# Kernel tuning notes

Hardware: AMD Instinct MI355X
Metric: run time of the kernel (lower is better)

The kernel has to match this reference:

```python
import math
import jax, jax.numpy as jnp
from jax import lax
import numpy as np

D_MODEL = 1024
BATCH = 32
SEQ = 2048
DEPTH = 4

CTX_LEN = 256
GRID_W = 64
CHUNK = 128

ML_HEADS = 4
ML_DH = 64
ML_W = ML_HEADS * ML_DH
ML_CONV = 3

DA_HEADS = 4
DA_DQK = 64
DA_DV = 2 * DA_DQK
DA_W = DA_HEADS * DA_DV

SG_GROUPS = 4
SG_W = 256
SG_DG = SG_W // SG_GROUPS

D_MIX = ML_W + DA_W + SG_W
ROPE_BASE = 10000.0
LN_EPS = 1e-5
DEEPNORM_ALPHA = (2 * DEPTH) ** 0.25
DEEPNORM_BETA = (8 * DEPTH) ** -0.25

COL_SPLIT = (('ml_qk', 2 * ML_W), ('ml_v', ML_W), ('ml_o', ML_W), ('ml_z', ML_W),
             ('ml_gates', 4 * ML_HEADS), ('da_q', DA_W), ('da_k', DA_W), ('da_v', DA_W),
             ('da_z', DA_W), ('sg_u', SG_W), ('sg_v', SG_W), ('sg_z', SG_W))
D_IN = sum(w for _, w in COL_SPLIT)


F32 = jnp.float32


def layer_norm(x):
    xf = x.astype(F32)
    xc = xf - jnp.mean(xf, -1, keepdims=True)
    return xc * lax.rsqrt(jnp.mean(xc * xc, -1, keepdims=True) + LN_EPS)


def split_cols(p):
    out, off = {}, 0
    for name, w in COL_SPLIT:
        out[name] = p[..., off:off + w]
        off += w
    return out


def dwconv_centred(x, w, b):
    y = lax.conv_general_dilated(x, w[:, None, :].astype(x.dtype), window_strides=(1,),
                                 padding=[(ML_CONV // 2, ML_CONV // 2)],
                                 dimension_numbers=('NWC', 'WIO', 'NWC'),
                                 feature_group_count=x.shape[-1])
    return y + b


def mlstm_zero_state(batch):
    return (jnp.zeros((batch, ML_HEADS, ML_DH, ML_DH), F32),
            jnp.zeros((batch, ML_HEADS, ML_DH), F32),
            jnp.zeros((batch, ML_HEADS), F32))


def mlstm_chunkwise(q, k, v, log_i, log_f, state0, want_h):
    bsz, nh, length, dh = q.shape
    nc = length // CHUNK
    to_chunks = lambda t: t.astype(F32).reshape(bsz, nh, nc, CHUNK, *t.shape[3:])
    qc, kc, vc = to_chunks(q), to_chunks(k), to_chunks(v)
    ic, fc = to_chunks(log_i), to_chunks(log_f)
    b = jnp.cumsum(fc, axis=-1)
    b_end = b[..., -1]
    g = b_end[..., None] - b + ic
    m_loc = jnp.max(g, -1)
    w = jnp.exp(g - m_loc[..., None])
    c_loc = jnp.einsum('bhcs,bhcsv,bhcsk->bhcvk', w, vc, kc)
    n_loc = jnp.einsum('bhcs,bhcsk->bhck', w, kc)

    def step(carry, xs):
        c_st, n_st, m_st = carry
        cl, nl, ml, be = xs
        m_new = jnp.maximum(be + m_st, ml)
        a = jnp.exp(be + m_st - m_new)
        s = jnp.exp(ml - m_new)
        c_new = a[..., None, None] * c_st + s[..., None, None] * cl
        n_new = a[..., None] * n_st + s[..., None] * nl
        return (c_new, n_new, m_new), carry

    lead = lambda t: jnp.moveaxis(t, 2, 0)
    final, starts = lax.scan(step, state0, (lead(c_loc), lead(n_loc), lead(m_loc), lead(b_end)))
    if not want_h:
        return None, final
    c_prev, n_prev, m_prev = (jnp.moveaxis(t, 0, 2) for t in starts)
    a_log = b + m_prev[..., None]
    d_log = b[..., :, None] - b[..., None, :] + ic[..., None, :]
    mask = jnp.tril(jnp.ones((CHUNK, CHUNK), bool))
    d_log = jnp.where(mask, d_log, -jnp.inf)
    m_j = jnp.maximum(a_log, jnp.max(d_log, -1))
    w_inter = jnp.exp(a_log - m_j)
    s = jnp.einsum('bhcjd,bhcsd->bhcjs', qc, kc) * jnp.exp(d_log - m_j[..., None])
    num = (w_inter[..., None] * jnp.einsum('bhcvk,bhcjk->bhcjv', c_prev, qc)
           + jnp.einsum('bhcjs,bhcsv->bhcjv', s, vc))
    den = w_inter * jnp.einsum('bhck,bhcjk->bhcj', n_prev, qc) + jnp.sum(s, -1)
    h = num / jnp.maximum(jnp.abs(den), jnp.exp(-m_j))[..., None]
    return h.reshape(bsz, nh, length, dh), final


def mlstm_inputs(sp, conv_w, conv_b):
    bsz, length, _ = sp['ml_v'].shape
    qk = jax.nn.silu(dwconv_centred(sp['ml_qk'], conv_w, conv_b))
    heads = lambda t: t.reshape(bsz, length, ML_HEADS, ML_DH).transpose(0, 2, 1, 3)
    q = heads(qk[..., :ML_W])
    k = heads(qk[..., ML_W:]) * (ML_DH ** -0.5)
    v = heads(sp['ml_v'])
    gates = sp['ml_gates'].astype(F32).reshape(bsz, length, 4, ML_HEADS).transpose(2, 0, 3, 1)
    fwd = (gates[0], jax.nn.log_sigmoid(gates[1]))
    bwd = (gates[2], jax.nn.log_sigmoid(gates[3]))
    return q, k, v, fwd, bwd


def mlstm_bidir(q, k, v, fwd, bwd, state_f, state_b, want_h):
    flip = lambda t: jnp.flip(t, axis=2)
    h_f, fin_f = mlstm_chunkwise(q, k, v, fwd[0], fwd[1], state_f, want_h)
    h_b, fin_b = mlstm_chunkwise(flip(q), flip(k), flip(v), flip(bwd[0]), flip(bwd[1]), state_b, want_h)
    h = h_f + flip(h_b) if want_h else None
    return h, fin_f, fin_b


def mlstm_output(h, sp, norm_g):
    bsz, length, _ = sp['ml_o'].shape
    h = h.transpose(0, 2, 1, 3)
    o = jax.nn.sigmoid(sp['ml_o'].astype(F32)).reshape(bsz, length, ML_HEADS, ML_DH)
    y = layer_norm(o * h).reshape(bsz, length, ML_W) * norm_g
    return (y * jax.nn.silu(sp['ml_z'].astype(F32))).astype(sp['ml_z'].dtype)


def axial_rope_tables(n_tokens):
    n_rows = n_tokens // GRID_W
    row = jnp.repeat(jnp.arange(n_rows, dtype=F32), GRID_W)
    col = jnp.tile(jnp.arange(GRID_W, dtype=F32), n_rows)
    half = DA_DQK // 2
    inv = ROPE_BASE ** (-jnp.arange(0, half, 2, dtype=F32) / half)
    ang_r, ang_c = row[:, None] * inv, col[:, None] * inv
    ang = jnp.concatenate([ang_r, ang_r, ang_c, ang_c], -1)
    return jnp.cos(ang), jnp.sin(ang)


def rotate_half(t):
    t1, t2 = jnp.split(t, 2, -1)
    return jnp.concatenate([-t2, t1], -1)


def apply_axial_rope(t, cos, sin):
    tf = t.astype(F32)
    tr, tc = jnp.split(tf, 2, -1)
    rot = jnp.concatenate([rotate_half(tr), rotate_half(tc)], -1)
    return (tf * cos[None, :, None, None, :] + rot * sin[None, :, None, None, :]).astype(t.dtype)


def diff_attn_heads(sp):
    bsz, length, _ = sp['da_q'].shape
    q = sp['da_q'].reshape(bsz, length, DA_HEADS, 2, DA_DQK)
    k = sp['da_k'].reshape(bsz, length, DA_HEADS, 2, DA_DQK)
    v = sp['da_v'].reshape(bsz, length, DA_HEADS, DA_DV)
    return q, k, v


def diff_attn_core(q, k, v, lam):
    s = jnp.einsum('bqhcd,bkhcd->bhcqk', q, k, preferred_element_type=F32) * (DA_DQK ** -0.5)
    p = jax.nn.softmax(s, axis=-1)
    a = p[:, :, 0] - lam * p[:, :, 1]
    return jnp.einsum('bhqk,bkhv->bqhv', a.astype(v.dtype), v)


def diff_attn_blocked(q, k, v, lam):
    bsz, length = q.shape[:2]
    nb = length // CHUNK
    qb = jnp.moveaxis(q.reshape(bsz, nb, CHUNK, *q.shape[2:]), 1, 0)
    ob = lax.map(lambda qq: diff_attn_core(qq, k, v, lam), qb)
    return jnp.moveaxis(ob, 0, 1).reshape(bsz, length, DA_HEADS, DA_DV)


def diff_attn_output(o, sp, norm_g, lam_init):
    bsz, length = o.shape[:2]
    of = o.astype(F32)
    y = of * lax.rsqrt(jnp.mean(of * of, -1, keepdims=True) + LN_EPS) * norm_g * (1.0 - lam_init)
    return (y.reshape(bsz, length, DA_W) * jax.nn.silu(sp['da_z'].astype(F32))).astype(sp['da_z'].dtype)


def spatial_gating(sp, norm_g, norm_b, w_s, b_s):
    bsz, length, _ = sp['sg_u'].shape
    nc = length // CHUNK
    u = jax.nn.gelu(sp['sg_u'].astype(F32), approximate=False)
    v = layer_norm(jax.nn.gelu(sp['sg_v'].astype(F32), approximate=False)) * norm_g + norm_b
    vg = v.reshape(bsz, nc, CHUNK, SG_GROUPS, SG_DG)
    vs = jnp.einsum('gpq,bcqgd->bcpgd', w_s.astype(F32), vg) + b_s.T[:, :, None]
    y = u * vs.reshape(bsz, length, SG_W)
    return (y * jax.nn.silu(sp['sg_z'].astype(F32))).astype(sp['sg_z'].dtype)


def hybrid_layer(xl, xc, c, c_ctx, w_mod, b_mod, w_in, b_in, conv_w, conv_b, ml_g,
                 lq1, lk1, lq2, lk2, da_g, sg_g, sg_b, w_s, b_s, w_out, ln_g, ln_b,
                 lam_init, cos, sin, need_ctx_out):
    dt = xl.dtype
    shift, scale, gate = jnp.split(jax.nn.silu(c) @ w_mod + b_mod, 3, -1)
    shift_c, scale_c, gate_c = jnp.split(jax.nn.silu(c_ctx) @ w_mod + b_mod, 3, -1)
    hl = (layer_norm(xl) * (1.0 + scale[:, None]) + shift[:, None]).astype(dt)
    hc = (layer_norm(xc) * (1.0 + scale_c) + shift_c).astype(xc.dtype)
    pl = split_cols(hl @ w_in + b_in)
    pc = split_cols(hc @ w_in + b_in)

    q_l, k_l, v_l, fwd_l, bwd_l = mlstm_inputs(pl, conv_w, conv_b)
    q_c, k_c, v_c, fwd_c, bwd_c = mlstm_inputs(pc, conv_w, conv_b)
    zero = mlstm_zero_state(xc.shape[0])
    h_c, st_f, st_b = mlstm_bidir(q_c, k_c, v_c, fwd_c, bwd_c, zero, zero, need_ctx_out)
    h_l, _, _ = mlstm_bidir(q_l, k_l, v_l, fwd_l, bwd_l, st_f, st_b, True)
    ml_l = mlstm_output(h_l, pl, ml_g)

    lam = (jnp.exp(jnp.sum(lq1.astype(F32) * lk1.astype(F32)))
           - jnp.exp(jnp.sum(lq2.astype(F32) * lk2.astype(F32))) + lam_init)
    dq_l, dk_l, dv_l = diff_attn_heads(pl)
    dq_c, dk_c, dv_c = diff_attn_heads(pc)
    dq_l = apply_axial_rope(dq_l, cos, sin)
    dk_l = apply_axial_rope(dk_l, cos, sin)
    k_all = jnp.concatenate([dk_l, dk_c], axis=1)
    v_all = jnp.concatenate([dv_l, dv_c], axis=1)
    da_l = diff_attn_output(diff_attn_blocked(dq_l, k_all, v_all, lam), pl, da_g, lam_init)

    sg_l = spatial_gating(pl, sg_g, sg_b, w_s, b_s)

    y_l = jnp.concatenate([ml_l, da_l, sg_l], -1) @ w_out
    xl_new = (layer_norm(DEEPNORM_ALPHA * xl + gate[:, None] * y_l) * ln_g + ln_b).astype(dt)
    if not need_ctx_out:
        return xl_new, None
    ml_c = mlstm_output(h_c, pc, ml_g)
    da_c = diff_attn_output(diff_attn_core(dq_c, dk_c, dv_c, lam), pc, da_g, lam_init)
    sg_c = spatial_gating(pc, sg_g, sg_b, w_s, b_s)
    y_c = jnp.concatenate([ml_c, da_c, sg_c], -1) @ w_out
    xc_new = (layer_norm(DEEPNORM_ALPHA * xc + gate_c * y_c) * ln_g + ln_b).astype(xc.dtype)
    return xl_new, xc_new


def setup_inputs(seed: int = 0) -> dict:
    key = jax.random.key(seed)
    ks = jax.random.split(key, 24)
    nrm = lambda k, shape, s: s * jax.random.normal(k, shape, F32)
    off = 0
    for name, w in COL_SPLIT:
        if name == 'ml_gates':
            break
        off += w
    bias_off = np.zeros((D_IN,), np.float32)
    f_init = np.linspace(3.0, 6.0, ML_HEADS).astype(np.float32)
    bias_off[off + ML_HEADS:off + 2 * ML_HEADS] = f_init
    bias_off[off + 3 * ML_HEADS:off + 4 * ML_HEADS] = f_init
    return {
        'x': nrm(ks[0], (BATCH, SEQ, D_MODEL), 1.0),
        'c': nrm(ks[1], (BATCH, D_MODEL), 1.0),
# ... rest of the reference not shown
```

## Files before the change

### kernel.hip

```cpp
#include <hip/hip_runtime.h>
#include <hip/hip_cooperative_groups.h>
#include <cstdio>
#include <cstdint>
namespace cg = cooperative_groups;

constexpr int DM = 1024, NBATCH = 32, SEQ = 2048, CTXL = 256, DEPTH = 4;
constexpr int ML = NBATCH * SEQ, MCX = NBATCH * CTXL, MTOT = ML + MCX;
constexpr int NIN = 4352, NINR = 4112;
constexpr int C_MLQ = 0, C_MLK = 256, C_MLV = 512, C_MLO = 768, C_MLZ = 1024, C_DAQ = 1280, C_DAK = 1792, C_DAV = 2304, C_DAZ = 2816,
              C_SGU = 3328, C_SGV = 3584, C_SGZ = 3840, C_GATE = 4096;
constexpr float LN_EPS = 1e-5f;
constexpr float DN_ALPHA = 1.681792830507429f;
constexpr float QSCALE = 0.125f * 1.4426950408889634f;

template <int O> __device__ __forceinline__ float xshf(float v) {
    if constexpr (O < 32) { return __int_as_float(__builtin_amdgcn_ds_swizzle(__float_as_int(v), (O << 10) | 0x1f)); }
    else { const auto r = __builtin_amdgcn_permlane32_swap(__float_as_uint(v), __float_as_uint(v), false, false);
           return __uint_as_float((threadIdx.x & 32) ? r[0] : r[1]); }
}
__device__ __forceinline__ float lshf(float v, int src_lane) { return __int_as_float(__builtin_amdgcn_ds_bpermute(src_lane << 2, __float_as_int(v))); }
namespace pg8 {
#define PG8_LAS __attribute__((address_space(3)))
typedef unsigned short bf16_t;
typedef short bf16x8 __attribute__((ext_vector_type(8)));
typedef float f32x4 __attribute__((ext_vector_type(4)));
typedef unsigned u32x4 __attribute__((ext_vector_type(4)));
constexpr int BM = 256, BK = 64, HALF = 128, HTB = HALF * BK * 2  , STAGE_BYTES = 8 * HTB, NXCD = 8, WGM = 8;

__host__ __device__ __forceinline__ int lds_byte(int r, int c) { const int st = (r >> 4) * 2 + (c >> 5), rr = r & 15, cc = c & 31, ob = rr * 64 + cc * 2; return st * 1024 + (ob ^ (((ob >> 9) & 1) << 5)); }
__host__ __device__ __forceinline__ void stage_rc(int b, int& R, int& C) { const int st = b / 1024, sb = b % 1024, swz = sb ^ (((sb >> 9) & 1) << 5); R = (st >> 1) * 16 + swz / 64; C = (st & 1) * 32 + (swz % 64) / 2; }
__host__ __device__ __forceinline__ int perm32(int rho) { const int n = rho >> 4, i = rho & 15; return 8 * (i >> 2) + 4 * n + (i & 3); }

struct Unit { int pm, pn; };
struct Gemm { const bf16_t* A; const bf16_t* Bt; int M, N, K; };

struct StaticOrder {
    int nM, nN, nwg, G, c;
    __host__ __device__ void init(int M, int N, int G_, int c_) { nM = M / BM; nN = N / BM; nwg = nM * nN; G = G_; c = c_; }
    __host__ __device__ bool next(int i, Unit& u) const {
        const long L = (long)i * G + c; if (L >= nwg) return false;
        int wgid = (int)L; { const int q = nwg / NXCD, r = nwg % NXCD, xcd = wgid % NXCD, off = wgid / NXCD; wgid = (xcd < r ? xcd * (q + 1) : r * (q + 1) + (xcd - r) * q) + off; }
        const int nig = WGM * nN, gid = wgid / nig, fm = gid * WGM, gsz = (nM - fm) < WGM ? (nM - fm) : WGM;
        u.pm = fm + ((wgid % nig) % gsz); u.pn = (wgid % nig) / gsz; return true;
    }
    __device__ __forceinline__ void a_ready(const Unit&) const {}
    __device__ __forceinline__ void done(const Unit&) const {}
};
__device__ __forceinline__ unsigned cvt_pk_bf16(float lo, float hi) { unsigned r; asm volatile("v_cvt_pk_bf16_f32 %0, %1, %2" : "=v"(r) : "v"(lo), "v"(hi)); return r; }
typedef float f32x2 __attribute__((ext_vector_type(2)));
typedef float f32x2 __attribute__((ext_vector_type(2)));
struct EpiIn {
    static constexpr bool PERM = true, AFTER_DRAIN = false;
    bf16_t* P; float* GATES; const float* bias; const float* rope;
    __device__ __forceinline__ void operator()(const f32x4 (&acc)[2][2][4][2], const Unit& u, int wr, int wc, int fr, int fq) const {
        const int row0 = u.pm * BM + wr * 64 + fr, colt = u.pn * BM, col0 = colt + wc * 32 + 8 * fq;
        const bool is_lat = u.pm < (ML / BM);
        const int mode = (u.pn == 5 || u.pn == 6) ? 1 : ((u.pn == 7 || u.pn == 8) ? 2 : (u.pn == 16 ? 3 : 0));
        const bool do_rope = (mode == 1 || mode == 2) && is_lat;
        const float sgn = (fq < 2) ? -1.f : 1.f;
        f32x4 bv[2][2];
#pragma unroll
        for (int bj = 0; bj < 2; ++bj)
#pragma unroll
            for (int n = 0; n < 2; ++n) bv[bj][n] = *(const f32x4*)(bias + col0 + bj * HALF + 4 * n);
#pragma unroll
        for (int ai = 0; ai < 2; ++ai)
#pragma unroll
            for (int m = 0; m < 4; ++m) {
                const int row = row0 + ai * HALF + m * 16;
                const int t = row & (SEQ - 1);
                const int pidx = (wc & 1) ? 32 + (t & 63) : (t >> 6);
                const float* tab = rope + (pidx * 16 + 8 * (fq & 1)) * 2;
#pragma unroll
                for (int bj = 0; bj < 2; ++bj) {
                    f32x4 v0 = acc[ai][bj][m][0] + bv[bj][0], v1 = acc[ai][bj][m][1] + bv[bj][1];
                    if (mode == 1 || mode == 2) {
                        f32x4 p0, p1;
#pragma unroll
                        for (int e = 0; e < 4; ++e) { p0[e] = xshf<32>(v0[e]); p1[e] = xshf<32>(v1[e]); }
                        if (do_rope) {
                            const f32x4 t0 = *(const f32x4*)(tab), t1 = *(const f32x4*)(tab + 4), t2 = *(const f32x4*)(tab + 8), t3 = *(const f32x4*)(tab + 12);
                            v0[0] = v0[0] * t0[0] + sgn * p0[0] * t0[1]; v0[1] = v0[1] * t0[2] + sgn * p0[1] * t0[3];
                            v0[2] = v0[2] * t1[0] + sgn * p0[2] * t1[1]; v0[3] = v0[3] * t1[2] + sgn * p0[3] * t1[3];
                            v1[0] = v1[0] * t2[0] + sgn * p1[0] * t2[1]; v1[1] = v1[1] * t2[2] + sgn * p1[1] * t2[3];
                            v1[2] = v1[2] * t3[0] + sgn * p1[2] * t3[1]; v1[3] = v1[3] * t3[2] + sgn * p1[3] * t3[3];
                        }
                        if (mode == 1) { v0 = v0 * QSCALE; v1 = v1 * QSCALE; }
                    }
                    if (mode == 3) {
                        if (wc == 0 && bj == 0 && fq < 2) { float* gp = GATES + (size_t)row * 16 + 8 * fq; *(f32x4*)gp = v0; *(f32x4*)(gp + 4) = v1; }
                    } else {
                        u32x4 w; w.x = cvt_pk_bf16(v0[0], v0[1]); w.y = cvt_pk_bf16(v0[2], v0[3]); w.z = cvt_pk_bf16(v1[0], v1[1]); w.w = cvt_pk_bf16(v1[2], v1[3]);
                        __builtin_nontemporal_store(w, (u32x4*)(P + (size_t)row * NIN + col0 + bj * HALF));
                    }
                }
            }
    }
};
struct EpiOut {
    static constexpr bool PERM = false, AFTER_DRAIN = false;
    const float* src_lat; const float* src_ctx; float* dst_lat; float* dst_ctx; const float* gate;
    const float* stats; const float* lng; const float* lnb; int use_ln;
    __device__ __forceinline__ void operator()(const f32x4 (&acc)[2][2][4][2], const Unit& u, int wr, int wc, int fr, int fq) const {
        const int rowt = u.pm * BM; const bool is_lat = u.pm < (ML / BM);
        const int bidx = is_lat ? (rowt >> 11) : 32;
        const float* src = is_lat ? src_lat + (size_t)rowt * DM : src_ctx + (size_t)(rowt - ML) * DM;
        float* dst = is_lat ? dst_lat + (size_t)rowt * DM : dst_ctx + (size_t)(rowt - ML) * DM;
        const int col0 = u.pn * BM + wc * 32 + 4 * fq;
        const float* g = gate + (size_t)bidx * 3072;
        f32x4 gv[2][2], lg[2][2], lb[2][2];
#pragma unroll
        for (int bj = 0; bj < 2; ++bj)
#pragma unroll
            for (int n = 0; n < 2; ++n) { gv[bj][n] = *(const f32x4*)(g + col0 + bj * HALF + n * 16);
                if (use_ln) { lg[bj][n] = *(const f32x4*)(lng + col0 + bj * HALF + n * 16); lb[bj][n] = *(const f32x4*)(lnb + col0 + bj * HALF + n * 16); }
                else { lg[bj][n] = (f32x4){1.f, 1.f, 1.f, 1.f}; lb[bj][n] = (f32x4){0.f, 0.f, 0.f, 0.f}; } }
#pragma unroll
        for (int ai = 0; ai < 2; ++ai)
#pragma unroll
            for (int m = 0; m < 4; ++m) {
                const int r = ai * HALF + wr * 64 + m * 16 + fr;
                const size_t off = (size_t)r * DM + col0;
                float mean = 0.f, rstd = 1.f;
                if (use_ln) { const f32x2 st = *(const f32x2*)(stats + (size_t)(rowt + r) * 2); mean = st.x; rstd = st.y; }
#pragma unroll
                for (int bj = 0; bj < 2; ++bj)
#pragma unroll
                    for (int n = 0; n < 2; ++n) {
                        const f32x4 rv = __builtin_nontemporal_load((const f32x4*)(src + off + bj * HALF + n * 16));
                        const f32x4 xv = (rv - mean) * rstd * lg[bj][n] + lb[bj][n];
                        __builtin_nontemporal_store(xv * DN_ALPHA + gv[bj][n] * acc[ai][bj][m][n], (f32x4*)(dst + off + bj * HALF + n * 16));
                    }
            }
    }
};
template <class Epi, class Sched, bool ALIGN_EPI = false, bool SP2 = false>
__device__ __forceinline__ void gemm_phase(PG8_LAS unsigned char* lds, const Gemm g, const Sched& S, const Epi& E) {
    int tid_l = threadIdx.x; asm volatile("" : "+v"(tid_l));
    const int tid = tid_l, wid = __builtin_amdgcn_readfirstlane(tid >> 6), lane = tid & 63, wr = wid >> 2, wc = wid & 3, fr = lane & 15, fq = lane >> 4;
    const int K = g.K, nt = K / BK;
    unsigned voffA[2], voffB[2];
#pragma unroll
    for (int i = 0; i < 2; ++i) { int R, C; stage_rc(tid * 16 + i * 8192, R, C); const int Rb = Epi::PERM ? ((R & ~31) + perm32(R & 31)) : R;
        voffA[i] = (unsigned)(R * K + C) * 2u; voffB[i] = (unsigned)(Rb * K + C) * 2u; }
    const size_t kstep = (size_t)(BK * 2);
    const size_t hstep = (size_t)HALF * K * 2;
    const size_t tstep = 2 * hstep;
    const unsigned ldsw = (unsigned)wid * 1024u;
    const int aoff = lds_byte(wr * 64 + fr, fq * 8), boff = lds_byte(wc * 32 + fr, fq * 8);
#define PG8_SA(b, h) (((b) * 2 + (h)) * HTB)
#define PG8_SB(b, h) ((4 + (b) * 2 + (h)) * HTB)
#define PG8_STAGE(bufoff, gbase, voff) do { _Pragma("unroll") for (int _i = 0; _i < 2; ++_i) \
        __builtin_amdgcn_global_load_lds((const unsigned*)((const char*)(gbase) + (voff)[_i]), (PG8_LAS unsigned*)(lds + (bufoff) + ldsw + _i * 8192), 16, 0, 0); } while (0)
#define PG8_LDA(dst, b, h) do { _Pragma("unroll") for (int m = 0; m < 4; ++m) _Pragma("unroll") for (int k = 0; k < 2; ++k) dst[m][k] = *(const PG8_LAS bf16x8*)(lds + PG8_SA(b, h) + aoff + m * 2048 + k * 1024); } while (0)
#define PG8_LDB(dst, b, h) do { _Pragma("unroll") for (int n = 0; n < 2; ++n) _Pragma("unroll") for (int k = 0; k < 2; ++k) dst[n][k] = *(const PG8_LAS bf16x8*)(lds + PG8_SB(b, h) + boff + n * 2048 + k * 1024); } while (0)
#define PG8_MMA(ai, bj, At, Bt) do { __builtin_amdgcn_s_setprio(1); _Pragma("unroll") for (int m = 0; m < 4; ++m) _Pragma("unroll") for (int n = 0; n < 2; ++n) _Pragma("unroll") for (int k = 0; k < 2; ++k) \
        acc[ai][bj][m][n] = __builtin_amdgcn_mfma_f32_16x16x32_bf16(Bt[n][k], At[m][k], acc[ai][bj][m][n], 0, 0, 0); __builtin_amdgcn_s_setprio(0); } while (0)
#define PG8_WAIT_V(n) asm volatile("s_waitcnt vmcnt(" #n ")" ::: "memory")
#define PG8_WAIT_L(n) asm volatile("s_waitcnt lgkmcnt(" #n ")" ::: "memory")
#define PG8_BAR __builtin_amdgcn_s_barrier()
#define PG8_SCHED __builtin_amdgcn_sched_barrier(0)
    Unit cur, nxt; int ui = 0;
    if (!S.next(0, cur)) return;
    f32x4 acc[2][2][4][2];
#pragma unroll
    for (int a = 0; a < 2; ++a)
#pragma unroll
        for (int b = 0; b < 2; ++b)
#pragma unroll
            for (int m = 0; m < 4; ++m)
#pragma unroll
                for (int n = 0; n < 2; ++n) acc[a][b][m][n] = (f32x4){0.f, 0.f, 0.f, 0.f};
    bf16x8 At[4][2], B0[2][2], B1[2][2];
    const char* cA = (const char*)g.A + (size_t)cur.pm * tstep; const char* cB = (const char*)g.Bt + (size_t)cur.pn * tstep;
    S.a_ready(cur);
    if constexpr (SP2) {
        PG8_STAGE(PG8_SB(0, 0), cB, voffB); PG8_STAGE(PG8_SB(0, 1), cB + hstep, voffB); PG8_STAGE(PG8_SA(0, 0), cA, voffA); PG8_STAGE(PG8_SA(0, 1), cA + hstep, voffA);
        if (wr == 1) PG8_BAR;
        PG8_WAIT_V(2); PG8_BAR;
        PG8_STAGE(PG8_SB(1, 0), cB + kstep, voffB); PG8_STAGE(PG8_SA(1, 0), cA + kstep, voffA); PG8_STAGE(PG8_SB(1, 1), cB + hstep + kstep, voffB);
        PG8_WAIT_V(6); PG8_BAR;
    } else {
        PG8_STAGE(PG8_SB(0, 0), cB, voffB); PG8_STAGE(PG8_SA(0, 0), cA, voffA); PG8_STAGE(PG8_SB(0, 1), cB + hstep, voffB); PG8_STAGE(PG8_SA(0, 1), cA + hstep, voffA);
        if (wr == 1) PG8_BAR;
        PG8_WAIT_V(4); PG8_BAR;
        PG8_STAGE(PG8_SB(1, 0), cB + kstep, voffB); PG8_STAGE(PG8_SA(1, 0), cA + kstep, voffA); PG8_STAGE(PG8_SB(1, 1), cB + hstep + kstep, voffB);
        PG8_WAIT_V(6); PG8_BAR;
    }
    for (;;) {
        const bool has_next = S.next(ui + 1, nxt);
        const char* nA = has_next ? (const char*)g.A + (size_t)nxt.pm * tstep : cA; const char* nB = has_next ? (const char*)g.Bt + (size_t)nxt.pn * tstep : cB;
        for (int t = 0; t < nt; t += 2) {
            const bool last = (t == nt - 2);
            const char* a1 = cA + (size_t)(t + 1) * kstep;
            const char* a2 = last ? nA : cA + (size_t)(t + 2) * kstep; const char* b2 = last ? nB : cB + (size_t)(t + 2) * kstep;
            const char* a3 = a2 + kstep; const char* b3 = b2 + kstep;
            if (last && has_next) S.a_ready(nxt);
            if constexpr (SP2) {
            PG8_LDB(B0, 0, 0); PG8_LDB(B1, 0, 1); PG8_SCHED; PG8_LDA(At, 0, 0); PG8_STAGE(PG8_SA(1, 1), a1 + hstep, voffA);
            PG8_WAIT_V(8); PG8_WAIT_L(0); PG8_BAR; PG8_MMA(0, 0, At, B0); PG8_MMA(0, 1, At, B1); PG8_BAR; PG8_SCHED;
            PG8_LDA(At, 0, 1); PG8_STAGE(PG8_SB(0, 0), b2, voffB); PG8_STAGE(PG8_SB(0, 1), b2 + hstep, voffB); PG8_STAGE(PG8_SA(0, 0), a2, voffA);
            PG8_WAIT_V(8); PG8_WAIT_L(0); PG8_BAR; PG8_MMA(1, 0, At, B0); PG8_MMA(1, 1, At, B1); PG8_BAR; PG8_SCHED;
            PG8_LDB(B0, 1, 0); PG8_LDB(B1, 1, 1); PG8_SCHED; PG8_LDA(At, 1, 0); PG8_STAGE(PG8_SA(0, 1), a2 + hstep, voffA);
            PG8_WAIT_V(8); PG8_WAIT_L(0); PG8_BAR; PG8_MMA(0, 0, At, B0); PG8_MMA(0, 1, At, B1); PG8_BAR; PG8_SCHED;
            PG8_LDA(At, 1, 1); PG8_STAGE(PG8_SB(1, 0), b3, voffB); PG8_STAGE(PG8_SB(1, 1), b3 + hstep, voffB); PG8_STAGE(PG8_SA(1, 0), a3, voffA);
            PG8_WAIT_V(8); PG8_WAIT_L(0); PG8_BAR; PG8_MMA(1, 0, At, B0); PG8_MMA(1, 1, At, B1); PG8_BAR; PG8_SCHED;
            } else {
            PG8_LDB(B0, 0, 0); PG8_SCHED; PG8_LDA(At, 0, 0); PG8_STAGE(PG8_SA(1, 1), a1 + hstep, voffA);
            PG8_WAIT_L(8); PG8_BAR; PG8_WAIT_L(0); PG8_MMA(0, 0, At, B0); PG8_BAR; PG8_SCHED;
            PG8_LDB(B1, 0, 1); PG8_STAGE(PG8_SB(0, 0), b2, voffB);
            PG8_BAR; PG8_WAIT_L(0); PG8_MMA(0, 1, At, B1); PG8_BAR;
            PG8_LDA(At, 0, 1); PG8_STAGE(PG8_SA(0, 0), a2, voffA);
            PG8_BAR; PG8_WAIT_L(0); PG8_MMA(1, 0, At, B0); PG8_BAR; PG8_SCHED;
            PG8_STAGE(PG8_SB(0, 1), b2 + hstep, voffB);
// ... 105 lines not shown
};


typedef const __attribute__((address_space(4))) struct Args* kargp_t;
#define KARGS() ({ kargp_t p_ = (kargp_t)__builtin_amdgcn_kernarg_segment_ptr(); asm volatile("" : "+s"(p_)); p_; })
__device__ __forceinline__ int fresh_tid() { int t = threadIdx.x; asm volatile("" : "+v"(t)); return t; }

__device__ __forceinline__ int win_orig_col(int n) { return n < 1280 ? n : (n < 4096 ? n + 16 : (n < 4112 ? n - 4096 + 1280 : -1)); }

__device__ __forceinline__ void transpose_item(const float* W, int ldw, bf16_t* WT, int k0, int n0, bool is_win, LAS float* scr, int lane) {
    const int np = n0 + (lane & 31); const int oc = is_win ? win_orig_col(np) : np;
#pragma unroll 8
    for (int i = 0; i < 32; ++i) { const int kk = 2 * i + (lane >> 5); scr[kk * 33 + (lane & 31)] = (oc >= 0) ? W[(size_t)(k0 + kk) * ldw + oc] : 0.f; }
    asm volatile("s_waitcnt lgkmcnt(0)" ::: "memory");
    const int c = lane & 7;
#pragma unroll
    for (int j = 0; j < 4; ++j) { const int n = (lane >> 3) + 8 * j; const LAS float* s = scr + (8 * c) * 33 + n;
        u32x4 o; o.x = pk2(s[0 * 33], s[1 * 33]); o.y = pk2(s[2 * 33], s[3 * 33]); o.z = pk2(s[4 * 33], s[5 * 33]); o.w = pk2(s[6 * 33], s[7 * 33]);
        *(u32x4*)(WT + (size_t)(n0 + n) * 1024 + k0 + 8 * c) = o; }
    asm volatile("s_waitcnt lgkmcnt(0)" ::: "memory");
}

__device__ __forceinline__ void prologue(ldsp lds, int G) {
    const kargp_t ap = KARGS();
    const int tid = fresh_tid(), lane = tid & 63, w = tid >> 6;
    const int gw = blockIdx.x * 8 + w, NGW = G * 8;
    bf16_t* WIN = (bf16_t*)(ap->ws + WS_WIN); bf16_t* WOUT = (bf16_t*)(ap->ws + WS_WOUT);
    LAS float* scr = (LAS float*)(lds + w * 8448);
    for (int it = gw; it < 8704 + 2048; it += NGW) {
        if (it < 8704) { const int l = it / 2176, r = it % 2176, kb = r / 136, nb = r % 136;
            transpose_item(ap->w_in + (size_t)l * 1024 * NINR, NINR, WIN + (size_t)l * NIN * 1024, kb * 64, nb * 32, true, scr, lane); }
        else { const int r2 = it - 8704, l = r2 / 512, r = r2 % 512, kb = r / 32, nb = r % 32;
            transpose_item(ap->w_out + (size_t)l * 1024 * 1024, 1024, WOUT + (size_t)l * 1024 * 1024, kb * 64, nb * 32, false, scr, lane); }
    }
    const int gt = blockIdx.x * 512 + tid, NGT = G * 512;
    float* BIAS = (float*)(ap->ws + WS_BIAS); float* ROPE = (float*)(ap->ws + WS_ROPE); bf16_t* WSB = (bf16_t*)(ap->ws + WS_WSB2);
    for (int i = gt; i < DEPTH * NIN; i += NGT) { const int l = i / NIN, n = i % NIN, oc = win_orig_col(n); BIAS[i] = oc >= 0 ? ap->b_in[l * NINR + oc] : 0.f; }
    for (int i = gt; i < DEPTH * 4 * 128 * 128; i += NGT) WSB[i] = f2bf(ap->w_s[i]);
    for (int i = gt; i < 96 * 16; i += NGT) { const int p = i >> 4, f = i & 15; const float pos = (float)(p < 32 ? p : p - 32);
        const float inv = powf(10000.f, -(float)f / 16.f); const float ang = pos * inv; ROPE[2 * i] = cosf(ang); ROPE[2 * i + 1] = sinf(ang); }
    __syncthreads();
    float* MOD = (float*)(ap->ws + WS_MOD);
    LAS float* SC = (LAS float*)lds;
    LAS float* RED = (LAS float*)(lds + 33 * 1024 * 4);
    bool table = false;
    for (int item = blockIdx.x; item < DEPTH * 48; item += G) {
        if (!table) { for (int i = tid; i < 33 * 1024; i += 512) { const float v = (i < 32 * 1024) ? ap->c[i] : ap->c_ctx[i - 32 * 1024]; SC[i] = silu_f(v); } table = true; }
        __syncthreads();
        const int l = item / 48, j0 = (item % 48) * 64;
        const float* wm = ap->w_mod + (size_t)l * 1024 * 3072 + j0 + lane;
        float acc[33];
#pragma unroll
        for (int r = 0; r < 33; ++r) acc[r] = 0.f;
#pragma unroll 4
        for (int k = w * 128; k < w * 128 + 128; k += 4) {
            const float w0 = wm[(size_t)k * 3072], w1 = wm[(size_t)(k + 1) * 3072], w2 = wm[(size_t)(k + 2) * 3072], w3 = wm[(size_t)(k + 3) * 3072];
#pragma unroll
            for (int r = 0; r < 33; ++r) { const f32x4 s = *(const LAS f32x4*)(SC + r * 1024 + k); acc[r] += (s[0] * w0 + s[1] * w1) + (s[2] * w2 + s[3] * w3); }
        }
        for (int ww = 0; ww < 8; ++ww) {
            if (w == ww) {
#pragma unroll
                for (int r = 0; r < 33; ++r) { if (ww == 0) RED[r * 64 + lane] = acc[r]; else RED[r * 64 + lane] += acc[r]; }
            }
            __syncthreads();
        }
        for (int i = tid; i < 33 * 64; i += 512) { const int r = i >> 6, j = i & 63; MOD[((size_t)l * 33 + r) * 3072 + j0 + j] = RED[i] + ap->b_mod[l * 3072 + j0 + j]; }
        __syncthreads();
    }
}

__device__ __forceinline__ void rowpass(int l, int G) {
    const kargp_t ap = KARGS();
    const int tid = fresh_tid(), lane = tid & 63, w = tid >> 6;
    const int gw = blockIdx.x * 8 + w, NGW = G * 8;
    const int nrows = (l == DEPTH) ? ML : MTOT;
    float* XC = (float*)(ap->ws + WS_XC); bf16_t* HL = (bf16_t*)(ap->ws + WS_HL); const float* MOD = (const float*)(ap->ws + WS_MOD);
#pragma unroll 4
    for (int m = gw; m < nrows; m += NGW) {
        const bool lat = m < ML;
        const float* src = (l == 0) ? (lat ? ap->x + (size_t)m * DM : ap->ctx + (size_t)(m - ML) * DM) : (lat ? ap->out + (size_t)m * DM : XC + (size_t)(m - ML) * DM);
        f32x4 v[4];
#pragma unroll
        for (int j = 0; j < 4; ++j) v[j] = __builtin_nontemporal_load((const f32x4*)(src + 4 * lane + 256 * j));
        if (l > 0) {
            float s = 0.f;
#pragma unroll
            for (int j = 0; j < 4; ++j) s += (v[j][0] + v[j][1]) + (v[j][2] + v[j][3]);
            const float mean = wave_sum(s) * (1.f / DM); float s2 = 0.f;
#pragma unroll
            for (int j = 0; j < 4; ++j) { v[j] = v[j] - mean; s2 += (v[j][0] * v[j][0] + v[j][1] * v[j][1]) + (v[j][2] * v[j][2] + v[j][3] * v[j][3]); }
            const float rstd = 1.f / sqrtf(wave_sum(s2) * (1.f / DM) + LN_EPS);
            float* dst = lat ? ap->out + (size_t)m * DM : XC + (size_t)(m - ML) * DM;
            if (l < DEPTH && lane == 0) { float* st = (float*)(ap->ws + WS_STATS) + (size_t)m * 2; st[0] = mean; st[1] = rstd; }
#pragma unroll
            for (int j = 0; j < 4; ++j) { const f32x4 g = *(const f32x4*)(ap->ln_g + (l - 1) * DM + 4 * lane + 256 * j), bb = *(const f32x4*)(ap->ln_b + (l - 1) * DM + 4 * lane + 256 * j);
                v[j] = v[j] * rstd * g + bb; if (l == DEPTH) *(f32x4*)(dst + 4 * lane + 256 * j) = v[j]; }
        }
        if (l < DEPTH) {
            float s = 0.f;
#pragma unroll
            for (int j = 0; j < 4; ++j) s += (v[j][0] + v[j][1]) + (v[j][2] + v[j][3]);
            const float mean = wave_sum(s) * (1.f / DM); float s2 = 0.f;
#pragma unroll
            for (int j = 0; j < 4; ++j) { v[j] = v[j] - mean; s2 += (v[j][0] * v[j][0] + v[j][1] * v[j][1]) + (v[j][2] * v[j][2] + v[j][3] * v[j][3]); }
            const float rstd = 1.f / sqrtf(wave_sum(s2) * (1.f / DM) + LN_EPS);
            const int bidx = lat ? (m >> 11) : 32;
            const float* md = MOD + ((size_t)l * 33 + bidx) * 3072;
            bf16_t* o = HL + (size_t)m * DM;
#pragma unroll
            for (int j = 0; j < 4; ++j) { const f32x4 sh = *(const f32x4*)(md + 4 * lane + 256 * j), sc = *(const f32x4*)(md + 1024 + 4 * lane + 256 * j);
                const f32x4 h = v[j] * rstd * (sc + 1.f) + sh; u32x2 pk; pk.x = pk2(h[0], h[1]); pk.y = pk2(h[2], h[3]); *(u32x2*)(o + 4 * lane + 256 * j) = pk; }
        }
    }
}

constexpr int AT_KB = 16384, AT_BUF = 32768, AT_OB = 0, AT_OS = 65536;
__device__ __forceinline__ void at_glds16(const void* gsrc, unsigned lds_dst) { unsigned keep;
    asm volatile("s_mov_b32 %0, m0\n\ts_mov_b32 m0, %2\n\ts_nop 0\n\tglobal_load_lds_dwordx4 %1, off\n\ts_mov_b32 m0, %0" : "=&s"(keep) : "v"(gsrc), "s"(lds_dst) : "memory"); }
__device__ __forceinline__ void attn_item(ldsp lds, int l, int b, int h, int qb, bool is_ctx, float lam, float lam_init) {
    const kargp_t ap = KARGS();
    const bf16_t* __restrict__ P = (const bf16_t*)(ap->ws + WS_P); bf16_t* __restrict__ mix = (bf16_t*)(ap->ws + WS_HL); const float* __restrict__ da_g = ap->da_g + l * 128;
    const int tid = fresh_tid(), lane = tid & 63, w = __builtin_amdgcn_readfirstlane(tid >> 6), r32 = lane & 31, hh = lane >> 5;
    const int c = w >> 2, wq = w & 3;
    const int qrow0 = (is_ctx ? ML + b * CTXL : b * SEQ) + qb * 128;
    bf16x8 qf[4];
    { const bf16_t* qp = P + (size_t)(qrow0 + wq * 32 + r32) * NIN + C_DAQ + h * 128 + c * 64 + 8 * hh;
#pragma unroll
      for (int ks = 0; ks < 4; ++ks) qf[ks] = *(const bf16x8*)(qp + 16 * ks); }
    f32x16 o[4];
#pragma unroll
    for (int d = 0; d < 4; ++d)
#pragma unroll
        for (int r = 0; r < 16; ++r) o[d][r] = 0.f;
    float mrun = 0.f, lrun = 0.f;
    f32x16 negm;
#pragma unroll
    for (int r = 0; r < 16; ++r) negm[r] = 0.f;
    const int ntiles = is_ctx ? 4 : 36;
    const int drow = lane >> 4, dpc = lane & 15;
    const unsigned ldsw = (unsigned)w * 2048u;
    const int vq = (lane & 15) >> 2, vlo = ((lane >> 4) & 1) * 2 + ((lane & 3) >> 1), vhalf8 = (lane & 1) * 8, vtr_row = (4 * hh + vq) * 256;
#define AT_TILE_ROW(t) (is_ctx ? (ML + b * CTXL + (t) * 64) : ((t) < 32 ? b * SEQ + (t) * 64 : ML + b * CTXL + ((t) - 32) * 64))
#define AT_DMA(t, bufo) do { const bf16_t* rp_ = P + (size_t)(AT_TILE_ROW(t) + 8 * w + drow) * NIN + h * 128; \
        _Pragma("unroll") for (int j_ = 0; j_ < 2; ++j_) { const int rr_ = 8 * w + 4 * j_ + drow; \
            at_glds16(rp_ + (size_t)(4 * j_) * NIN + C_DAK + ((dpc ^ (rr_ & 15)) << 3), (unsigned)__builtin_amdgcn_readfirstlane((int)(lds0 + (unsigned)(bufo) + ldsw + j_ * 1024))); \
            at_glds16(rp_ + (size_t)(4 * j_) * NIN + C_DAV + ((dpc ^ ((rr_ & 3) << 2)) << 3), (unsigned)__builtin_amdgcn_readfirstlane((int)(lds0 + (unsigned)(bufo) + AT_KB + ldsw + j_ * 1024))); } } while (0)
    const unsigned lds0 = (unsigned)(size_t)lds;
    __syncthreads();
#define AT_BAR() do { __builtin_amdgcn_s_barrier(); asm volatile("" ::: "memory"); } while (0)
    AT_DMA(0, 0); AT_DMA(1, AT_BUF);
    asm volatile("s_waitcnt vmcnt(4)" ::: "memory");
    AT_BAR();
    if (c == 1) AT_BAR();
    int bo = 0, bn = 2 * AT_BUF;
    for (int t = 0; t < ntiles; ++t) {
        f32x16 p0, p1;
#pragma unroll
        for (int ks = 0; ks < 4; ++ks) {
            const bf16x8 k0 = *(const LAS bf16x8*)(lds + bo + r32 * 256 + (((c * 8 + 2 * ks + hh) ^ (r32 & 15)) << 4));
            const bf16x8 k1 = *(const LAS bf16x8*)(lds + bo + (32 + r32) * 256 + (((c * 8 + 2 * ks + hh) ^ (r32 & 15)) << 4));
            if (ks == 0) { p0 = MFMA32(k0, qf[0], negm); p1 = MFMA32(k1, qf[0], negm); }
            else { p0 = MFMA32(k0, qf[ks], p0); p1 = MFMA32(k1, qf[ks], p1); }
        }
        float tm = fmaxf(fmaxf(p0[0], p0[1]), p1[0]);
#pragma unroll
        for (int r = 1; r < 16; ++r) tm = fmaxf(fmaxf(tm, p0[r]), p1[r]);
// ... 443 lines not shown

struct XcdBarrier {
    unsigned* bar; unsigned x;
    volatile LAS unsigned* st;
};

__device__ __forceinline__ XcdBarrier xcd_barrier_post(unsigned* bar, volatile LAS unsigned* st) {
    XcdBarrier b; b.bar = bar; b.x = xb_xcc_id(); b.st = st;
    if (threadIdx.x == 0) (void)xb_add(&bar[XB_XCNT(b.x)], 1u);
    return b;
}
__device__ __forceinline__ void xcd_barrier_complete(unsigned* bar, unsigned x, unsigned& nloc, unsigned& nx) {
    const unsigned G = gridDim.x * gridDim.y * gridDim.z;
    unsigned sum, cnt, mine, sp = 0u;
    for (;;) {
        sum = 0u; cnt = 0u; mine = 0u;
#pragma unroll
        for (unsigned j = 0; j < 16; ++j) { const unsigned c = xb_ld(&bar[XB_XCNT(j)]); sum += c; cnt += (c > 0u) ? 1u : 0u; mine = (j == x) ? c : mine; }
        if (sum == G) break;
        __builtin_amdgcn_s_sleep(1);
        if ((++sp & 255u) == 0u) { if (xb_ld(&bar[XB_TMO])) break; if (sp > XB_SPIN_CAP) { atomicAdd(&bar[XB_TMO], 1u); break; } }
    }
    nloc = mine > 0u ? mine : 1u; nx = cnt > 0u ? cnt : 1u;
}

__device__ __forceinline__ void xcd_barrier(const XcdBarrier& b) {
    asm volatile("s_waitcnt vmcnt(0)" ::: "memory");
    __syncthreads();
    if (threadIdx.x == 0) {
        unsigned* bar = b.bar;
        __builtin_amdgcn_s_waitcnt(0);
        unsigned nloc = b.st[0], nx = b.st[1];
        if (nloc == 0u) { xcd_barrier_complete(bar, b.x, nloc, nx); b.st[0] = nloc; b.st[1] = nx; }
        const unsigned old = xb_add(&bar[XB_XSUB(b.x)], 1u);
        const unsigned gen = old / nloc;
        if (old + 1u == (gen + 1u) * nloc) {
            __builtin_amdgcn_fence(__ATOMIC_RELEASE, "agent");
            asm volatile("s_waitcnt vmcnt(0)" ::: "memory");
            const unsigned og = xb_add(&bar[XB_TOP], 1u);
            const unsigned tg = og / nx;
            if (og + 1u == (tg + 1u) * nx) xb_add(&bar[XB_TOPGEN], 1u);
            else XB_SPIN(xb_ld(&bar[XB_TOPGEN]) == tg, bar);
            __builtin_amdgcn_fence(__ATOMIC_ACQUIRE, "agent");
            xb_add(&bar[XB_XGEN(b.x)], 1u);
            asm volatile("s_waitcnt vmcnt(0)" ::: "memory");
        } else {
            XB_SPIN(xb_ld(&bar[XB_XGEN(b.x)]) == gen, bar);
            __builtin_amdgcn_fence(__ATOMIC_ACQUIRE, "agent");
            asm volatile("s_waitcnt vmcnt(0)" ::: "memory");
        }
    }
    __syncthreads();
}

template <int SP> __device__ __forceinline__ void mixer_sub(ldsp lds, int l, int rep, float lam, float lam_init) {
    const bool need_ctx = l < DEPTH - 1;
    unsigned* ctl; { const kargp_t ap = KARGS(); ctl = (unsigned*)(ap->ws + WS_CTL) + rep * 2048; }
    const int ncc = need_ctx ? 18 : 16;
    const int n_ac = need_ctx ? 32 : 0, n_c = 16 * ncc, n_sg = need_ctx ? 72 : 64;
    const int total = SP == 0 ? 128 + 288 : (SP == 1 ? 32 : 128 + n_ac + n_c + n_sg);
    volatile LAS int* slot = (volatile LAS int*)(lds + LDS_SLOT);
    const int myx = (int)(__builtin_amdgcn_s_getreg((3 << 11) | 20) & 7u);
    for (int k = 0; k < 8; ++k) {
        const int x = (myx + k) & 7;
        unsigned* ctr = ctl + ((l * 3 + SP) * 8 + x) * 16;
        for (;;) {
            __syncthreads();
            if (threadIdx.x == 0) *slot = (int)atomicAdd(ctr, 1u);
            __syncthreads();
            int it = *slot;
            it = __builtin_amdgcn_readfirstlane(it);
            if (it >= total) break;
            if (SP == 0) {
                if (it < 128) { const int pair = x * 16 + (it >> 4); attn_item(lds, l, pair >> 2, pair & 3, it & 15, false, lam, lam_init); continue; }
                it -= 128;
                mlstm_A(lds, l, x * 16 + it / 18, it % 18);
            } else if (SP == 1) {
                mlstm_B(l, x * 16 + (it >> 1), it & 1);
            } else {
                if (it < 128) { it += 128; const int pair = x * 16 + (it >> 4); attn_item(lds, l, pair >> 2, pair & 3, it & 15, false, lam, lam_init); continue; }
                it -= 128;
                if (it < n_ac) { const int pair = x * 16 + (it >> 1); attn_item(lds, l, pair >> 2, pair & 3, it & 1, true, lam, lam_init); continue; }
                it -= n_ac;
                if (it < n_c) { mlstm_C(lds, l, x * 16 + it / ncc, (it % ncc) + (need_ctx ? 0 : 2)); continue; }
                it -= n_c;
                const int row0 = (it < 64) ? (4 * x + (it >> 4)) * SEQ + (it & 15) * 128 : ML + (4 * x + ((it - 64) >> 1)) * CTXL + ((it - 64) & 1) * 128;
                sgu_item(lds, l, row0);
            }
        }
    }
}
__device__ __forceinline__ void mixer_phase(ldsp lds, int l, const XcdBarrier& xb, int rep = 0) {
    float lam, lam_init;
    { const kargp_t ap = KARGS();
      float d1 = 0.f, d2 = 0.f;
      const float* q1 = ap->lq1 + l * 64; const float* k1 = ap->lk1 + l * 64; const float* q2 = ap->lq2 + l * 64; const float* k2 = ap->lk2 + l * 64;
      for (int i = 0; i < 64; ++i) { d1 += q1[i] * k1[i]; d2 += q2[i] * k2[i]; }
      lam_init = 0.8f - 0.6f * expf(-0.3f * (float)l);
      lam = expf(d1) - expf(d2) + lam_init; }
    mixer_sub<0>(lds, l, rep, lam, lam_init);
    xcd_barrier(xb);
    mixer_sub<1>(lds, l, rep, lam, lam_init);
    xcd_barrier(xb);
    mixer_sub<2>(lds, l, rep, lam, lam_init);
}

typedef float f32x4g __attribute__((ext_vector_type(4)));
__device__ __forceinline__ void inproj_phase(ldsp lds, int l, int G) {
    const kargp_t ap = KARGS(); unsigned char* ws = ap->ws;
    {
        pg8::Gemm g{(const pg8::bf16_t*)(ws + WS_HL), (const pg8::bf16_t*)(ws + WS_WIN) + (size_t)l * NIN * 1024, MTOT, 4096, DM};
        pg8::StaticOrder S; S.init(MTOT, 4096, G, (int)blockIdx.x);
        pg8::EpiIn E{(pg8::bf16_t*)(ws + WS_P), (float*)(ws + WS_GATES), (const float*)(ws + WS_BIAS) + l * NIN, (const float*)(ws + WS_ROPE)};
        pg8::gemm_phase<pg8::EpiIn, pg8::StaticOrder, true, true>(lds, g, S, E);
    }
    {
        const int tid = fresh_tid(), lane = tid & 63, w = tid >> 6, fr = lane & 15, fq = lane >> 4;
        const bf16_t* HL = (const bf16_t*)(ws + WS_HL); const bf16_t* WG = (const bf16_t*)(ws + WS_WIN) + ((size_t)l * NIN + 4096) * 1024;
        float* GATES = (float*)(ws + WS_GATES); const float bias = ((const float*)(ws + WS_BIAS))[l * NIN + 4096 + fr];
        for (int task = blockIdx.x * 8 + w; task < MTOT / 16; task += G * 8) {
            const bf16_t* ap_ = HL + (size_t)(task * 16 + fr) * DM + 8 * fq; const bf16_t* bp_ = WG + (size_t)fr * DM + 8 * fq;
            f32x4g acc = {0.f, 0.f, 0.f, 0.f};
#pragma unroll 8
            for (int kk = 0; kk < 32; ++kk) acc = __builtin_amdgcn_mfma_f32_16x16x32_bf16(*(const bf16x8*)(ap_ + kk * 32), *(const bf16x8*)(bp_ + kk * 32), acc, 0, 0, 0);
#pragma unroll
            for (int r = 0; r < 4; ++r) GATES[(size_t)(task * 16 + fq * 4 + r) * 16 + fr] = acc[r] + bias;
        }
    }
}
__device__ __forceinline__ void outproj_phase(ldsp lds, int l, int G) {
    const kargp_t ap = KARGS(); unsigned char* ws = ap->ws;
    const int Mo = (l == DEPTH - 1) ? ML : MTOT;
    pg8::Gemm g{(const pg8::bf16_t*)(ws + WS_HL), (const pg8::bf16_t*)(ws + WS_WOUT) + (size_t)l * 1024 * 1024, Mo, DM, DM};
    pg8::StaticOrder S; S.init(Mo, DM, G, (int)blockIdx.x);
    pg8::EpiOut E{l == 0 ? ap->x : ap->out, l == 0 ? ap->ctx : (const float*)(ws + WS_XC), ap->out, (float*)(ws + WS_XC), (const float*)(ws + WS_MOD) + (size_t)l * 33 * 3072 + 2048,
                  (const float*)(ws + WS_STATS), ap->ln_g + (l > 0 ? l - 1 : 0) * DM, ap->ln_b + (l > 0 ? l - 1 : 0) * DM, l > 0 ? 1 : 0};
    pg8::gemm_phase<pg8::EpiOut, pg8::StaticOrder, true, true>(lds, g, S, E);
}
template <int L> __device__ __forceinline__ void layer_body(ldsp lds, int G, const XcdBarrier& xb) {
    inproj_phase(lds, L, G);
    xcd_barrier(xb);
    mixer_phase(lds, L, xb);
    xcd_barrier(xb);
    outproj_phase(lds, L, G);
    xcd_barrier(xb);
    rowpass(L + 1, G);
    if (L + 1 < DEPTH) xcd_barrier(xb);
}
__global__ void __launch_bounds__(512, 2) fwd_kernel(Args a) {
    extern __shared__ __attribute__((aligned(16))) unsigned char lds_raw[];
    cg::grid_group grid = cg::this_grid();
    ldsp lds = (ldsp)lds_raw;
    const int G = gridDim.x;
    volatile LAS unsigned* xst = (volatile LAS unsigned*)(lds + LDS_SLOT + 32);
    if (threadIdx.x == 0) { xst[0] = 0u; xst[1] = 0u; }
    __syncthreads();
    const XcdBarrier xb = xcd_barrier_post((unsigned*)(a.ws + WS_CTL) + 8192, xst);
    prologue(lds, G);
    grid.sync();
    rowpass(0, G);
    xcd_barrier(xb);
    layer_body<0>(lds, G, xb); layer_body<1>(lds, G, xb); layer_body<2>(lds, G, xb); layer_body<3>(lds, G, xb);
}

extern "C" void kernel_launch(void* const* d_in, const int* in_sizes, int n_in, void* d_out, int out_size, void* d_ws, size_t ws_size, hipStream_t stream) {
    static int grid = 0;
    if (grid == 0) {
        int dev = 0, cus = 0, per_cu = 0;
        if (hipGetDevice(&dev) != hipSuccess || hipDeviceGetAttribute(&cus, hipDeviceAttributeMultiprocessorCount, dev) != hipSuccess) { fprintf(stderr, "device query failed\n"); grid = -1; return; }
        if (hipFuncSetAttribute((const void*)fwd_kernel, hipFuncAttributeMaxDynamicSharedMemorySize, LDS_BYTES) != hipSuccess) { fprintf(stderr, "hipFuncSetAttribute failed\n"); grid = -1; return; }
        if (hipOccupancyMaxActiveBlocksPerMultiprocessor(&per_cu, (const void*)fwd_kernel, 512, LDS_BYTES) != hipSuccess || per_cu < 1) fprintf(stderr, "occupancy query: %d\n", per_cu);
        (void)hipGetLastError();
        if (ws_size < WS_END) { fprintf(stderr, "workspace too small: %zu < %zu\n", ws_size, (size_t)WS_END); grid = -1; return; }
        grid = cus;
    }
    if (grid < 0) return;
    (void)hipMemsetAsync((char*)d_ws + WS_CTL, 0, CTL_BYTES, stream);
    Args a{};
    const float** ap = (const float**)&a;
    for (int i = 0; i < 23; ++i) ap[i] = (const float*)d_in[i];
    a.out = (float*)d_out; a.ws = (unsigned char*)d_ws;
    void* args[] = {&a};
    hipError_t e = hipLaunchCooperativeKernel((const void*)fwd_kernel, dim3(grid), dim3(512), args, LDS_BYTES, stream);
    if (e != hipSuccess) fprintf(stderr, "cooperative launch failed: %s (grid %d)\n", hipGetErrorString(e), grid);
}
```

Baseline: 8.386 ms.

## Skip dead context-tile columns in last-layer inproj, reorder mixer items, drop nontemporal hints

In the last layer, the in-projection GEMM now computes all latent tiles but only the column tiles of the context rows that later stages still read, since context outputs are discarded after the final layer. Within the third mixer sub-phase, SGU items are now scheduled before mLSTM C items. Nontemporal loads and stores in the in-projection epilogue, output epilogue and row pass become ordinary cached accesses. The goals are to avoid unneeded GEMM work, balance the mixer tail, and let L2 hold data that is reused. The column-liveness list is hardcoded, and mlstm_C now runs as a fall-through with no bound check.

```diff
diff --git a/kernel.hip b/kernel.hip
--- a/kernel.hip
+++ b/kernel.hip
@@ -91,7 +91,7 @@
                         if (wc == 0 && bj == 0 && fq < 2) { float* gp = GATES + (size_t)row * 16 + 8 * fq; *(f32x4*)gp = v0; *(f32x4*)(gp + 4) = v1; }
                     } else {
                         u32x4 w; w.x = cvt_pk_bf16(v0[0], v0[1]); w.y = cvt_pk_bf16(v0[2], v0[3]); w.z = cvt_pk_bf16(v1[0], v1[1]); w.w = cvt_pk_bf16(v1[2], v1[3]);
-                        __builtin_nontemporal_store(w, (u32x4*)(P + (size_t)row * NIN + col0 + bj * HALF));
+                        *(u32x4*)(P + (size_t)row * NIN + col0 + bj * HALF) = w;
                     }
                 }
             }
@@ -127,9 +127,9 @@
                 for (int bj = 0; bj < 2; ++bj)
 #pragma unroll
                     for (int n = 0; n < 2; ++n) {
-                        const f32x4 rv = __builtin_nontemporal_load((const f32x4*)(src + off + bj * HALF + n * 16));
+                        const f32x4 rv = *(const f32x4*)(src + off + bj * HALF + n * 16);
                         const f32x4 xv = (rv - mean) * rstd * lg[bj][n] + lb[bj][n];
-                        __builtin_nontemporal_store(xv * DN_ALPHA + gv[bj][n] * acc[ai][bj][m][n], (f32x4*)(dst + off + bj * HALF + n * 16));
+                        *(f32x4*)(dst + off + bj * HALF + n * 16) = xv * DN_ALPHA + gv[bj][n] * acc[ai][bj][m][n];
                     }
             }
     }
@@ -401,7 +401,7 @@
         const float* src = (l == 0) ? (lat ? ap->x + (size_t)m * DM : ap->ctx + (size_t)(m - ML) * DM) : (lat ? ap->out + (size_t)m * DM : XC + (size_t)(m - ML) * DM);
         f32x4 v[4];
 #pragma unroll
-        for (int j = 0; j < 4; ++j) v[j] = __builtin_nontemporal_load((const f32x4*)(src + 4 * lane + 256 * j));
+        for (int j = 0; j < 4; ++j) v[j] = *(const f32x4*)(src + 4 * lane + 256 * j);
         if (l > 0) {
             float s = 0.f;
 #pragma unroll
@@ -1011,10 +1011,11 @@
                 it -= 128;
                 if (it < n_ac) { const int pair = x * 16 + (it >> 1); attn_item(lds, l, pair >> 2, pair & 3, it & 1, true, lam, lam_init); continue; }
                 it -= n_ac;
-                if (it < n_c) { mlstm_C(lds, l, x * 16 + it / ncc, (it % ncc) + (need_ctx ? 0 : 2)); continue; }
-                it -= n_c;
-                const int row0 = (it < 64) ? (4 * x + (it >> 4)) * SEQ + (it & 15) * 128 : ML + (4 * x + ((it - 64) >> 1)) * CTXL + ((it - 64) & 1) * 128;
-                sgu_item(lds, l, row0);
+                if (it < n_sg) {
+                    const int row0 = (it < 64) ? (4 * x + (it >> 4)) * SEQ + (it & 15) * 128 : ML + (4 * x + ((it - 64) >> 1)) * CTXL + ((it - 64) & 1) * 128;
+                    sgu_item(lds, l, row0); continue; }
+                it -= n_sg;
+                mlstm_C(lds, l, x * 16 + it / ncc, (it % ncc) + (need_ctx ? 0 : 2));
             }
         }
     }
@@ -1034,14 +1035,32 @@
     mixer_sub<2>(lds, l, rep, lam, lam_init);
 }
 
+struct OrderLast {
+    pg8::StaticOrder base; int G, c;
+    __device__ void init(int G_, int c_) { base.init(ML, 4096, G_, c_); G = G_; c = c_; }
+    __device__ bool next(int i, pg8::Unit& u) const {
+        const int L = i * G + c;
+        if (L < 4096) return base.next(i, u);
+        const int r = L - 4096; if (r >= 32 * 6) return false;
+        const int live[6] = {1, 2, 7, 8, 9, 10};
+        const int j = r % 6; u.pm = ML / 256 + r / 6; u.pn = j == 0 ? 1 : j == 1 ? 2 : j == 2 ? 7 : j == 3 ? 8 : j == 4 ? 9 : 10; (void)live; return true;
+    }
+    __device__ __forceinline__ void a_ready(const pg8::Unit&) const {}
+    __device__ __forceinline__ void done(const pg8::Unit&) const {}
+};
 typedef float f32x4g __attribute__((ext_vector_type(4)));
 __device__ __forceinline__ void inproj_phase(ldsp lds, int l, int G) {
     const kargp_t ap = KARGS(); unsigned char* ws = ap->ws;
     {
         pg8::Gemm g{(const pg8::bf16_t*)(ws + WS_HL), (const pg8::bf16_t*)(ws + WS_WIN) + (size_t)l * NIN * 1024, MTOT, 4096, DM};
-        pg8::StaticOrder S; S.init(MTOT, 4096, G, (int)blockIdx.x);
         pg8::EpiIn E{(pg8::bf16_t*)(ws + WS_P), (float*)(ws + WS_GATES), (const float*)(ws + WS_BIAS) + l * NIN, (const float*)(ws + WS_ROPE)};
-        pg8::gemm_phase<pg8::EpiIn, pg8::StaticOrder, true, true>(lds, g, S, E);
+        if (l == DEPTH - 1) {
+            OrderLast S; S.init(G, (int)blockIdx.x);
+            pg8::gemm_phase<pg8::EpiIn, OrderLast, true, true>(lds, g, S, E);
+        } else {
+            pg8::StaticOrder S; S.init(MTOT, 4096, G, (int)blockIdx.x);
+            pg8::gemm_phase<pg8::EpiIn, pg8::StaticOrder, true, true>(lds, g, S, E);
+        }
     }
     {
         const int tid = fresh_tid(), lane = tid & 63, w = tid >> 6, fr = lane & 15, fq = lane >> 4;
```

Measured after the change: 8.329 ms. About the same (-0.7%).
